# Optimization experiments

Hardware: AMD Instinct MI355X
Metric: run time of the kernel (lower is better)

## Reference

```python
"""Hybrid interleaved decoder trunk: 4 post-norm (DeepNorm) layers with adaLN conditioning.

Layer i uses token mixer (i mod 2) alone: even layers use DeepSeek-V3-style multi-head latent
attention (low-rank q / kv latents, decoupled shared rotary key, causal softmax); odd layers use
the HGRN2 gated linear recurrence with state expansion (chunkwise form, learned per-layer forget-gate
lower bound that grows with depth, output gate). Every token mixer is followed by a dense SwiGLU FFN.
Each sub-layer: h = x*(1+scale)+shift ; x = LayerNorm(alpha*x + (1+gate)*sublayer(h)),
where (shift, scale, gate) = Linear(silu(c)).

Inputs : x (BATCH, SEQ, D_MODEL) float32, c (BATCH, D_MODEL) float32,
         positions (BATCH, SEQ) int32 absolute token positions (rotary), plus parameters.
Output : (BATCH, SEQ, D_MODEL).
"""
import jax, jax.numpy as jnp
from jax import lax

D_MODEL = 1024
BATCH = 16
SEQ = 2048
DEPTH = 4

N_MIXERS = 2
N_MLA = (DEPTH + 1) // 2
N_HGRN = DEPTH // 2

MLA_HEADS = 16
QK_NOPE = 64
QK_ROPE = 32
V_HEAD = 64
Q_LORA = 768
KV_LORA = 256
ROPE_THETA = 10000.0
Q_BLOCK = 128

HGRN_EXPAND = 128
HGRN_HEADS = D_MODEL // HGRN_EXPAND
HGRN_V = D_MODEL // HGRN_HEADS
HGRN_CHUNK = 64

D_FF = -(-8 * D_MODEL // (3 * 256)) * 256

ALPHA = (2.0 * DEPTH) ** 0.25
BETA = (8.0 * DEPTH) ** -0.25
LN_EPS = 1e-5
RMS_EPS = 1e-6


def layer_norm(x, g, b):
    xf = x.astype(jnp.float32)
    mu = jnp.mean(xf, -1, keepdims=True)
    var = jnp.mean(jnp.square(xf - mu), -1, keepdims=True)
    return ((xf - mu) * lax.rsqrt(var + LN_EPS) * g + b).astype(x.dtype)


def rms_norm(x, g):
    xf = x.astype(jnp.float32)
    ms = jnp.mean(jnp.square(xf), -1, keepdims=True)
    return (xf * lax.rsqrt(ms + RMS_EPS) * g).astype(x.dtype)


def rope_cos_sin(positions):
    inv_freq = ROPE_THETA ** (-jnp.arange(0, QK_ROPE, 2, dtype=jnp.float32) / QK_ROPE)
    ang = positions.astype(jnp.float32)[..., None] * inv_freq
    return jnp.cos(ang), jnp.sin(ang)


def apply_rope(x, cos, sin):
    x1, x2 = jnp.split(x.astype(jnp.float32), 2, axis=-1)
    return jnp.concatenate([x1 * cos - x2 * sin, x1 * sin + x2 * cos], -1).astype(x.dtype)


def causal_mla_attention(q_nope, q_rope, k_nope, k_rope, v):
    S = q_nope.shape[1]
    scale = (QK_NOPE + QK_ROPE) ** -0.5
    neg = jnp.finfo(jnp.float32).min
    outs = []
    for blk in range(S // Q_BLOCK):
        q0 = blk * Q_BLOCK
        kend = q0 + Q_BLOCK
        s = (jnp.einsum('bqhd,bkhd->bhqk', q_nope[:, q0:kend], k_nope[:, :kend])
             + jnp.einsum('bqhr,bkr->bhqk', q_rope[:, q0:kend], k_rope[:, :kend]))
        s = s.astype(jnp.float32) * scale
        mask = (q0 + jnp.arange(Q_BLOCK))[:, None] >= jnp.arange(kend)[None, :]
        p = jax.nn.softmax(jnp.where(mask, s, neg), axis=-1).astype(v.dtype)
        outs.append(jnp.einsum('bhqk,bkhd->bqhd', p, v[:, :kend]))
    return jnp.concatenate(outs, axis=1)


def mla(h, cos, sin, w_in, q_norm_g, w_qb, kv_norm_g, w_kvb, w_o):
    B, S, _ = h.shape
    proj = h @ w_in
    q_lat, kv_lat, k_rope = jnp.split(proj, [Q_LORA, Q_LORA + KV_LORA], axis=-1)
    q = (rms_norm(q_lat, q_norm_g) @ w_qb).reshape(B, S, MLA_HEADS, QK_NOPE + QK_ROPE)
    kv = (rms_norm(kv_lat, kv_norm_g) @ w_kvb).reshape(B, S, MLA_HEADS, QK_NOPE + V_HEAD)
    q_nope, q_rope = jnp.split(q, [QK_NOPE], axis=-1)
    k_nope, v = jnp.split(kv, [QK_NOPE], axis=-1)
    q_rope = apply_rope(q_rope, cos[:, :, None, :], sin[:, :, None, :])
    k_rope = apply_rope(k_rope, cos, sin)
    o = causal_mla_attention(q_nope, q_rope, k_nope, k_rope, v)
    return o.reshape(B, S, MLA_HEADS * V_HEAD) @ w_o


def chunk_gated_recurrence(q, k, v, log_f):
    B, S, H, K = q.shape
    V = v.shape[-1]
    C = HGRN_CHUNK
    N = S // C

    def to_chunks(t):
        return t.reshape(B, N, C, H, t.shape[-1]).transpose(1, 0, 3, 2, 4)

    causal = jnp.tril(jnp.ones((C, C), dtype=bool))[:, :, None]

    def step(state, inp):
        q_c, k_c, v_c, g_c = inp
        b = jnp.cumsum(g_c, axis=-2)
        diff = b[..., :, None, :] - b[..., None, :, :]
        decay = jnp.where(causal, jnp.exp(jnp.where(causal, diff, 0.0)), 0.0)
        attn = jnp.einsum('bhtk,bhsk,bhtsk->bhts', q_c, k_c, decay)
        o = (jnp.einsum('bhts,bhsv->bhtv', attn, v_c)
             + jnp.einsum('bhtk,bhkv->bhtv', q_c * jnp.exp(b), state))
        b_last = b[..., -1:, :]
        state = (jnp.exp(b_last[..., 0, :])[..., None] * state
                 + jnp.einsum('bhsk,bhsv->bhkv', k_c * jnp.exp(b_last - b), v_c))
        return state, o

    state0 = jnp.zeros((B, H, K, V), jnp.float32)
    _, o = lax.scan(step, state0, (to_chunks(q), to_chunks(k), to_chunks(v), to_chunks(log_f)))
    return o.transpose(1, 0, 3, 2, 4).reshape(B, S, H, V)


def hgrn2(h, lb, w_in, g_norm_g, w_o):
    B, S, _ = h.shape
    HK = HGRN_HEADS * HGRN_EXPAND
    HV = HGRN_HEADS * HGRN_V
    q, fx, i, g = jnp.split(h @ w_in, [HK, 2 * HK, 2 * HK + HV], axis=-1)
    q = jax.nn.silu(q.astype(jnp.float32)).reshape(B, S, HGRN_HEADS, HGRN_EXPAND)
    fx = fx.astype(jnp.float32).reshape(B, S, HGRN_HEADS, HGRN_EXPAND)
    lb = lb.astype(jnp.float32).reshape(HGRN_HEADS, HGRN_EXPAND)
    sig = jax.nn.sigmoid(fx)
    f = lb + (1.0 - lb) * sig
    log_f = jnp.log(f)
    k = 1.0 - f
    v = i.astype(jnp.float32).reshape(B, S, HGRN_HEADS, HGRN_V)
    o = chunk_gated_recurrence(q, k, v, log_f)
    o = rms_norm(o, g_norm_g).reshape(B, S, HV).astype(h.dtype)
    return (o * jax.nn.silu(g)) @ w_o


def swiglu(h, w_in, w_out):
    gate, up = jnp.split(h @ w_in, 2, axis=-1)
    return (jax.nn.silu(gate) * up) @ w_out


def ada_mod(c, w, b):
    mod = (jax.nn.silu(c) @ w + b)[:, None, :]
    shift, scale, gate = jnp.split(mod, 3, axis=-1)
    return shift, scale, gate


def _w(k, shape, fan_in, scale=1.0):
    return jax.random.normal(k, shape, jnp.float32) * (scale * fan_in ** -0.5)


def setup_inputs(seed: int = 0) -> dict:
    key = jax.random.key(seed)
    ks = jax.random.split(key, 24)
    D = D_MODEL
    x = jax.random.normal(ks[0], (BATCH, SEQ, D), jnp.float32)
    c = jax.random.normal(ks[1], (BATCH, D), jnp.float32)
    offsets = jax.random.randint(ks[2], (BATCH, 1), 0, 4096, dtype=jnp.int32)
    positions = offsets + jnp.arange(SEQ, dtype=jnp.int32)[None, :]
    mla_w_in = _w(ks[3], (N_MLA, D, Q_LORA + KV_LORA + QK_ROPE), D)
    mla_q_norm = 1.0 + 0.02 * jax.random.normal(ks[4], (N_MLA, Q_LORA), jnp.float32)
    mla_w_qb = _w(ks[5], (N_MLA, Q_LORA, MLA_HEADS * (QK_NOPE + QK_ROPE)), Q_LORA)
    mla_kv_norm = 1.0 + 0.02 * jax.random.normal(ks[6], (N_MLA, KV_LORA), jnp.float32)
    mla_w_kvb = _w(ks[7], (N_MLA, KV_LORA, MLA_HEADS * (QK_NOPE + V_HEAD)), KV_LORA)
    mla_w_o = _w(ks[8], (N_MLA, MLA_HEADS * V_HEAD, D), MLA_HEADS * V_HEAD, BETA)
    hgrn_lb = 0.5 * jax.random.normal(ks[9], (N_HGRN, HGRN_HEADS * HGRN_EXPAND), jnp.float32)
    hgrn_w_in = _w(ks[10], (N_HGRN, D, 2 * HGRN_HEADS * HGRN_EXPAND + HGRN_HEADS * HGRN_V + D), D)
    hgrn_g_norm = 1.0 + 0.02 * jax.random.normal(ks[11], (N_HGRN, HGRN_V), jnp.float32)
    hgrn_w_o = _w(ks[12], (N_HGRN, HGRN_HEADS * HGRN_V, D), HGRN_HEADS * HGRN_V, BETA)
    ffn_w_in = _w(ks[13], (DEPTH, D, 2 * D_FF), D)
    ffn_w_out = _w(ks[14], (DEPTH, D_FF, D), D_FF, BETA)
    ada_w = _w(ks[15], (DEPTH, 2, D, 3 * D), D, 0.1)
    ada_b = 0.01 * jax.random.normal(ks[16], (DEPTH, 2, 3 * D), jnp.float32)
    ln_g = 1.0 + 0.02 * jax.random.normal(ks[17], (DEPTH, 2, D), jnp.float32)
    ln_b = 0.01 * jax.random.normal(ks[18], (DEPTH, 2, D), jnp.float32)
    return {'x': x, 'c': c, 'positions': positions,
            'mla_w_in': mla_w_in, 'mla_q_norm': mla_q_norm, 'mla_w_qb': mla_w_qb,
            'mla_kv_norm': mla_kv_norm, 'mla_w_kvb': mla_w_kvb, 'mla_w_o': mla_w_o,
            'hgrn_lb': hgrn_lb, 'hgrn_w_in': hgrn_w_in, 'hgrn_g_norm': hgrn_g_norm, 'hgrn_w_o': hgrn_w_o,
            'ffn_w_in': ffn_w_in, 'ffn_w_out': ffn_w_out,
            'ada_w': ada_w, 'ada_b': ada_b, 'ln_g': ln_g, 'ln_b': ln_b}


def reference(x, c, positions, mla_w_in, mla_q_norm, mla_w_qb, mla_kv_norm, mla_w_kvb, mla_w_o,
              hgrn_lb, hgrn_w_in, hgrn_g_norm, hgrn_w_o, ffn_w_in, ffn_w_out,
              ada_w, ada_b, ln_g, ln_b):
    cos, sin = rope_cos_sin(positions)
    lb_soft = jax.nn.softmax(hgrn_lb.astype(jnp.float32), axis=0)
    lower_bounds = jnp.cumsum(lb_soft, axis=0) - lb_soft[0]
    for layer in range(DEPTH):
        j = layer // N_MIXERS
        shift, scale, gate = ada_mod(c, ada_w[layer, 0], ada_b[layer, 0])
        h = x * (1.0 + scale) + shift
        if layer % N_MIXERS == 0:
            y = mla(h, cos, sin, mla_w_in[j], mla_q_norm[j], mla_w_qb[j],
                    mla_kv_norm[j], mla_w_kvb[j], mla_w_o[j])
        else:
            y = hgrn2(h, lower_bounds[j], hgrn_w_in[j], hgrn_g_norm[j], hgrn_w_o[j])
        x = layer_norm(ALPHA * x + (1.0 + gate) * y, ln_g[layer, 0], ln_b[layer, 0])
        shift, scale, gate = ada_mod(c, ada_w[layer, 1], ada_b[layer, 1])
        h = x * (1.0 + scale) + shift
        y = swiglu(h, ffn_w_in[layer], ffn_w_out[layer])
        x = layer_norm(ALPHA * x + (1.0 + gate) * y, ln_g[layer, 1], ln_b[layer, 1])
    return x
```

## Files before the change

kernel.hip:

```cpp
#include <hip/hip_runtime.h>
#include <hip/hip_cooperative_groups.h>
#include <cstdio>
#include <cstdint>
#include <cmath>
namespace cg = cooperative_groups;

__device__ __forceinline__ int mk_tid() { int t = (int)threadIdx.x; asm volatile("" : "+v"(t)); return t; }
__device__ __forceinline__ int mk_bid() { int t = (int)blockIdx.x; asm volatile("" : "+s"(t)); return t; }
__device__ __forceinline__ int mk_grid() { int t = (int)gridDim.x; asm volatile("" : "+s"(t)); return t; }
namespace pg8 {
#define PG8_LAS __attribute__((address_space(3)))
typedef unsigned short bf16_t;
typedef short bf16x8 __attribute__((ext_vector_type(8)));
typedef float f32x4 __attribute__((ext_vector_type(4)));
typedef unsigned u32x4 __attribute__((ext_vector_type(4)));
constexpr int BM = 256, BK = 64, HALF = 128, HTB = HALF * BK * 2  , STAGE_BYTES = 8 * HTB, NXCD = 8, WGM = 8;

__host__ __device__ __forceinline__ int lds_byte(int r, int c) { const int st = (r >> 4) * 2 + (c >> 5), rr = r & 15, cc = c & 31, ob = rr * 64 + cc * 2; return st * 1024 + (ob ^ (((ob >> 9) & 1) << 5)); }
__host__ __device__ __forceinline__ void stage_rc(int b, int& R, int& C) { const int st = b / 1024, sb = b % 1024, swz = sb ^ (((sb >> 9) & 1) << 5); R = (st >> 1) * 16 + swz / 64; C = (st & 1) * 32 + (swz % 64) / 2; }
__host__ __device__ __forceinline__ int perm32(int rho) { const int n = rho >> 4, i = rho & 15; return 8 * (i >> 2) + 4 * n + (i & 3); }

struct Unit { int pm, pn; };
struct Gemm { const bf16_t* A; const bf16_t* Bt; int M, N, K; };

// ... 127 lines not shown
#undef PG8_WAIT_V
#undef PG8_WAIT_L
#undef PG8_BAR
#undef PG8_SCHED
}
}

#define LAS __attribute__((address_space(3)))
typedef unsigned short bf16_t;
typedef short bf16x8 __attribute__((ext_vector_type(8)));
typedef short bf16x4 __attribute__((ext_vector_type(4)));
typedef float f32x4 __attribute__((ext_vector_type(4)));
typedef float f32x16 __attribute__((ext_vector_type(16)));
typedef unsigned u32x4 __attribute__((ext_vector_type(4)));
typedef unsigned u32x2 __attribute__((ext_vector_type(2)));

constexpr int M_TOK = 32768, DM = 1024, SEQ = 2048, NB = 16;
constexpr int FF = 2816;
constexpr float ALPHA = 1.681792830507429f;
constexpr float LN_EPS = 1e-5f, RMS_EPS = 1e-6f;
constexpr float QSCALE = 0.10206207261596575f * 1.4426950408889634f;

constexpr size_t MiB = 1u << 20;
constexpr size_t WS_MOD = 0, WS_LB = 3 * MiB / 2, WS_TAB = 2 * MiB;
constexpr size_t W_MWIN = 6 * MiB, W_MWQB = 11 * MiB, W_MWKVB = 31 * MiB / 2, W_MWO = 35 * MiB / 2, W_HWIN = 43 * MiB / 2, W_HWO = 75 * MiB / 2,
                 W_FWIN = 83 * MiB / 2, W_FWOUT = 171 * MiB / 2;
constexpr size_t WS_H = 108 * MiB, WS_R = 172 * MiB;
constexpr size_t R_T = WS_R, R_PROJ = WS_R, R_Q = WS_R, R_LATQ = WS_R + 132 * MiB, R_LATKV = WS_R + 180 * MiB, R_O = WS_R + 132 * MiB,
                 R_KR = WS_R + 196 * MiB, R_KN = WS_R + 198 * MiB, R_VT = WS_R + 262 * MiB;
constexpr size_t R_QS = WS_R, R_LOGF = WS_R + 64 * MiB, R_VV = WS_R + 192 * MiB, R_GS = WS_R + 256 * MiB;
constexpr size_t WS_END = WS_R + 326 * MiB;
constexpr int LDS_BYTES = 131072 + 64;
constexpr size_t WS_BAR = WS_LB + 65536;

struct Params {
    const float* x; const float* c; const int* pos;
    const float* mla_qn; const float* mla_kvn; const float* hgrn_lb; const float* hgrn_gn;
    const float* ada_w; const float* ada_b; const float* ln_g; const float* ln_b;
    float* X; unsigned char* ws;
    const float* wsrc[8];
    float invf[16];
    int ph_lo, ph_hi;
};
typedef const __attribute__((address_space(4))) Params* ParamsPtr;
struct WType { int K, N, layers, mode; size_t dst; int drows; };
constexpr WType WT[8] = {
    {1024, 1056, 2, 0, W_MWIN, 1280}, {768, 1536, 2, 0, W_MWQB, 1536}, {256, 2048, 2, 2, W_MWKVB, 2048}, {1024, 1024, 2, 0, W_MWO, 1024},
    {1024, 4096, 2, 0, W_HWIN, 4096}, {1024, 1024, 2, 0, W_HWO, 1024}, {1024, 5632, 4, 1, W_FWIN, 5632}, {2816, 1024, 4, 0, W_FWOUT, 1024} };
constexpr int wt_items(int t) { return (WT[t].K / 64) * (WT[t].N / 32); }
constexpr int wt_total() { int s = 0; for (int t = 0; t < 8; ++t) s += wt_items(t) * WT[t].layers; return s; }

__device__ __forceinline__ unsigned pk2(float lo, float hi) { unsigned r; asm volatile("v_cvt_pk_bf16_f32 %0, %1, %2" : "=v"(r) : "v"(lo), "v"(hi)); return r; }
__device__ __forceinline__ float bf2f(unsigned short h) { return __uint_as_float((unsigned)h << 16); }
__device__ __forceinline__ float wave_sum(float v) {
#pragma unroll
    for (int o = 1; o < 64; o <<= 1) v += __shfl_xor(v, o);
    return v;
}
__device__ __forceinline__ float fast_rcp(float x) { return __builtin_amdgcn_rcpf(x); }
__device__ __forceinline__ float sigmoidf_(float x) { return fast_rcp(1.f + __expf(-x)); }
__device__ __forceinline__ float siluf_(float x) { return x * sigmoidf_(x); }
__device__ __forceinline__ int crow(int r, int hi) { return (r & 3) + 8 * (r >> 2) + 4 * hi; }
__device__ __forceinline__ f32x16 mfma32(bf16x8 a, bf16x8 b, f32x16 c) { return __builtin_amdgcn_mfma_f32_32x32x16_bf16(a, b, c, 0, 0, 0); }

struct EpiProj {
    static constexpr bool PERM = false, AFTER_DRAIN = false;
// ... 33 lines not shown
    }
};
struct EpiBf16 {
    static constexpr bool PERM = true, AFTER_DRAIN = false;
    bf16_t* O; int ldc;
    __device__ __forceinline__ void operator()(const pg8::f32x4 (&acc)[2][2][4][2], const pg8::Unit& u, int wr, int wc, int fr, int fq) const {
        const int row0 = u.pm * 256 + wr * 64 + fr, col0 = u.pn * 256 + wc * 32 + 8 * fq;
#pragma unroll
        for (int ai = 0; ai < 2; ++ai)
#pragma unroll
            for (int m = 0; m < 4; ++m) { bf16_t* rp = O + (size_t)(row0 + ai * 128 + m * 16) * ldc + col0;
#pragma unroll
                for (int bj = 0; bj < 2; ++bj) { const f32x4 a0 = acc[ai][bj][m][0], a1 = acc[ai][bj][m][1];
                    u32x4 w; w.x = pk2(a0[0], a0[1]); w.y = pk2(a0[2], a0[3]); w.z = pk2(a1[0], a1[1]); w.w = pk2(a1[2], a1[3]); *(u32x4*)(rp + bj * 128) = w; } }
    }
};
struct EpiVT {
    static constexpr bool PERM = true, AFTER_DRAIN = false;
    bf16_t* VT;
    __device__ __forceinline__ void operator()(const pg8::f32x4 (&acc)[2][2][4][2], const pg8::Unit& u, int wr, int wc, int fr, int fq) const {
        const int row0 = u.pm * 256 + wr * 64 + fr, tok0 = u.pn * 256 + wc * 32 + 8 * fq;
        bf16_t* base = VT + (size_t)(tok0 >> 11) * (1024 * 2048) + (tok0 & 2047);
#pragma unroll
        for (int ai = 0; ai < 2; ++ai)
#pragma unroll
            for (int m = 0; m < 4; ++m) { bf16_t* rp = base + (size_t)(row0 + ai * 128 + m * 16) * 2048;
#pragma unroll
                for (int bj = 0; bj < 2; ++bj) { const f32x4 a0 = acc[ai][bj][m][0], a1 = acc[ai][bj][m][1];
                    u32x4 w; w.x = pk2(a0[0], a0[1]); w.y = pk2(a0[2], a0[3]); w.z = pk2(a1[0], a1[1]); w.w = pk2(a1[2], a1[3]); *(u32x4*)(rp + bj * 128) = w; } }
    }
};
struct EpiResid {
    static constexpr bool PERM = false, AFTER_DRAIN = false;
    float* X; const float* modrow;
    __device__ __forceinline__ void operator()(const pg8::f32x4 (&acc)[2][2][4][2], const pg8::Unit& u, int wr, int wc, int fr, int fq) const {
        const int row0 = u.pm * 256 + wr * 64 + fr, col0 = u.pn * 256 + wc * 32 + 4 * fq;
        const int b = (u.pm * 256) >> 11; const float* gp = modrow + (size_t)b * 3072 + 2048 + col0;
        f32x4 gt[2][2];
#pragma unroll
        for (int bj = 0; bj < 2; ++bj)
#pragma unroll
            for (int n = 0; n < 2; ++n) gt[bj][n] = *(const f32x4*)(gp + bj * 128 + n * 16) + 1.0f;
#pragma unroll
        for (int ai = 0; ai < 2; ++ai)
#pragma unroll
            for (int m = 0; m < 4; ++m) { float* rp = X + (size_t)(row0 + ai * 128 + m * 16) * 1024 + col0;
#pragma unroll
                for (int bj = 0; bj < 2; ++bj)
#pragma unroll
                    for (int n = 0; n < 2; ++n) { f32x4* xp = (f32x4*)(rp + bj * 128 + n * 16); const f32x4 xo = *xp; *xp = xo * ALPHA + gt[bj][n] * acc[ai][bj][m][n]; } }
    }
};
struct EpiSwiGLU {
    static constexpr bool PERM = true, AFTER_DRAIN = false;
    bf16_t* T;
    __device__ __forceinline__ void operator()(const pg8::f32x4 (&acc)[2][2][4][2], const pg8::Unit& u, int wr, int wc, int fr, int fq) const {
        const int row0 = u.pm * 256 + wr * 64 + fr, col0 = u.pn * 128 + wc * 32 + 8 * fq;
#pragma unroll
        for (int ai = 0; ai < 2; ++ai)
#pragma unroll
            for (int m = 0; m < 4; ++m) {
                const f32x4 g0 = acc[ai][0][m][0], g1 = acc[ai][0][m][1], u0 = acc[ai][1][m][0], u1 = acc[ai][1][m][1];
                u32x4 w;
                w.x = pk2(siluf_(g0[0]) * u0[0], siluf_(g0[1]) * u0[1]); w.y = pk2(siluf_(g0[2]) * u0[2], siluf_(g0[3]) * u0[3]);
                w.z = pk2(siluf_(g1[0]) * u1[0], siluf_(g1[1]) * u1[1]); w.w = pk2(siluf_(g1[2]) * u1[2], siluf_(g1[3]) * u1[3]);
                *(u32x4*)(T + (size_t)(row0 + ai * 128 + m * 16) * FF + col0) = w; }
    }
};
struct EpiHgrnIn {
    static constexpr bool PERM = true, AFTER_DRAIN = false;
    bf16_t* QS; float* LOGF; const float* lb;
    __device__ __forceinline__ void operator()(const pg8::f32x4 (&acc)[2][2][4][2], const pg8::Unit& u, int wr, int wc, int fr, int fq) const {
        const int row0 = u.pm * 256 + wr * 64 + fr, region = u.pn >> 2, col0 = (u.pn & 3) * 256 + wc * 32 + 8 * fq;
        if (region == 1) {
#pragma unroll
            for (int bj = 0; bj < 2; ++bj) { const f32x4 l0 = *(const f32x4*)(lb + col0 + bj * 128), l1 = *(const f32x4*)(lb + col0 + bj * 128 + 4);
#pragma unroll
                for (int ai = 0; ai < 2; ++ai)
#pragma unroll
                    for (int m = 0; m < 4; ++m) { float* op = LOGF + (size_t)(row0 + ai * 128 + m * 16) * 1024 + col0 + bj * 128;
                        const f32x4 a0 = acc[ai][bj][m][0], a1 = acc[ai][bj][m][1]; f32x4 r0, r1;
#pragma unroll
                        for (int e = 0; e < 4; ++e) { r0[e] = __logf(l0[e] + (1.f - l0[e]) * sigmoidf_(a0[e])); r1[e] = __logf(l1[e] + (1.f - l1[e]) * sigmoidf_(a1[e])); }
// ... 142 lines not shown
    {
        float* TAB = (float*)(p.ws + WS_TAB);
        for (int gi = mk_bid() * 512 + tid; gi < M_TOK * 16; gi += G * 512) {
            const int m = gi >> 4, i = gi & 15; const float ang = (float)p.pos[m] * p.invf[i];
            const double r = (double)ang, q = rint(r * 0.63661977236758134308), t = fma(-q, 1.57079632679489661923, r), t2 = t * t;
            const double s = t * (1.0 + t2 * (-1.0 / 6 + t2 * (1.0 / 120 + t2 * (-1.0 / 5040 + t2 * (1.0 / 362880 + t2 * (-1.0 / 39916800 + t2 * (1.0 / 6227020800.0)))))));
            const double c = 1.0 + t2 * (-0.5 + t2 * (1.0 / 24 + t2 * (-1.0 / 720 + t2 * (1.0 / 40320 + t2 * (-1.0 / 3628800 + t2 * (1.0 / 479001600.0))))));
            const int qi = ((int)q) & 3; double cc, ss;
            if (qi == 0) { cc = c; ss = s; } else if (qi == 1) { cc = -s; ss = c; } else if (qi == 2) { cc = -c; ss = -s; } else { cc = s; ss = -c; }
            TAB[(size_t)m * 32 + i] = (float)cc; TAB[(size_t)m * 32 + 16 + i] = (float)ss; }
    }
    {
        for (int gi = mk_bid() * 512 + tid; gi < 2 * 224 * 128; gi += G * 512) { const int l = gi / (224 * 128), r = gi % (224 * 128);
            *(u32x4*)(p.ws + W_MWIN + (size_t)l * 1280 * 1024 * 2 + (size_t)1056 * 1024 * 2 + (size_t)r * 16) = (u32x4){0u, 0u, 0u, 0u}; }
    }
    __syncthreads();
    {
        LAS float* scr = (LAS float*)(lds + wave * 8448);
        const int gw = mk_bid() * 8 + wave, NGW = G * 8;
        for (int it = gw; it < wt_total(); it += NGW) {
            int r = it;
#pragma unroll
            for (int t = 0; t < 8; ++t) {
                const int ni = wt_items(t) * WT[t].layers;
                if (r >= 0 && r < ni) { const int l = r / wt_items(t), item = r % wt_items(t);
                    transpose_item(p.wsrc[t] + (size_t)l * WT[t].K * WT[t].N, (bf16_t*)(p.ws + WT[t].dst) + (size_t)l * WT[t].drows * WT[t].K, WT[t].K, WT[t].N, WT[t].mode, item, scr, lane); }
                r -= ni;
            }
        }
    }
}

#undef p
__device__ __forceinline__ void norm_phase(const float* src, float* dst, bool do_ln, const float* g, const float* bta, bool do_h, const float* modrow, bf16_t* H) {
    const int tid_ = mk_tid(), lane = tid_ & 63, wave = __builtin_amdgcn_readfirstlane(tid_ >> 6); const int gw = mk_bid() * 8 + wave, NGW = mk_grid() * 8;
    for (int m = gw; m < M_TOK; m += NGW) {
        const int b = m >> 11; const f32x4* xr = (const f32x4*)(src + (size_t)m * 1024) + lane;
        f32x4 v[4];
#pragma unroll
        for (int j = 0; j < 4; ++j) v[j] = xr[64 * j];
        if (do_ln) {
            float s = 0.f;
#pragma unroll
            for (int j = 0; j < 4; ++j) s += (v[j][0] + v[j][1]) + (v[j][2] + v[j][3]);
            const float mean = wave_sum(s) * (1.f / 1024.f); float s2 = 0.f;
#pragma unroll
            for (int j = 0; j < 4; ++j) { v[j] = v[j] - mean; s2 += (v[j][0] * v[j][0] + v[j][1] * v[j][1]) + (v[j][2] * v[j][2] + v[j][3] * v[j][3]); }
            const float rstd = 1.0f / sqrtf(wave_sum(s2) * (1.f / 1024.f) + LN_EPS);
#pragma unroll
            for (int j = 0; j < 4; ++j) { const f32x4 gg = *((const f32x4*)g + lane + 64 * j), bb = *((const f32x4*)bta + lane + 64 * j); v[j] = v[j] * rstd * gg + bb; }
        }
        if (do_ln || src != dst) { f32x4* xo = (f32x4*)(dst + (size_t)m * 1024) + lane;
#pragma unroll
            for (int j = 0; j < 4; ++j) xo[64 * j] = v[j]; }
        if (do_h) { const f32x4* sh = (const f32x4*)(modrow + (size_t)b * 3072) + lane; const f32x4* sc = (const f32x4*)(modrow + (size_t)b * 3072 + 1024) + lane;
            u32x2* ho = (u32x2*)(H + (size_t)m * 1024) + lane;
#pragma unroll
            for (int j = 0; j < 4; ++j) { const f32x4 h = v[j] * (sc[64 * j] + 1.0f) + sh[64 * j]; u32x2 w; w.x = pk2(h[0], h[1]); w.y = pk2(h[2], h[3]); ho[64 * j] = w; } }
    }
}

__device__ __forceinline__ void latnorm_phase(const float* PROJ, const float* qn, const float* kvn, const float* tab, bf16_t* LATQ, bf16_t* LATKV, bf16_t* KR) {
    const int tid_ = mk_tid(), lane = tid_ & 63, wave = __builtin_amdgcn_readfirstlane(tid_ >> 6); const int gw = mk_bid() * 8 + wave, NGW = mk_grid() * 8;
    for (int m = gw; m < M_TOK; m += NGW) {
        const float* pr = PROJ + (size_t)m * 1056;
        f32x4 v[3]; float s = 0.f;
#pragma unroll
        for (int j = 0; j < 3; ++j) { v[j] = *((const f32x4*)pr + lane + 64 * j); s += (v[j][0] * v[j][0] + v[j][1] * v[j][1]) + (v[j][2] * v[j][2] + v[j][3] * v[j][3]); }
        const f32x4 kv = *((const f32x4*)(pr + 768) + lane); const float s2 = (kv[0] * kv[0] + kv[1] * kv[1]) + (kv[2] * kv[2] + kv[3] * kv[3]);
        const float rq = 1.0f / sqrtf(wave_sum(s) * (1.f / 768.f) + RMS_EPS), rkv = 1.0f / sqrtf(wave_sum(s2) * (1.f / 256.f) + RMS_EPS);
#pragma unroll
        for (int j = 0; j < 3; ++j) { const f32x4 gg = *((const f32x4*)qn + lane + 64 * j); const f32x4 o = v[j] * rq * gg; u32x2 w; w.x = pk2(o[0], o[1]); w.y = pk2(o[2], o[3]);
            *((u32x2*)(LATQ + (size_t)m * 768) + lane + 64 * j) = w; }
        { const f32x4 gg = *((const f32x4*)kvn + lane); const f32x4 o = kv * rkv * gg; u32x2 w; w.x = pk2(o[0], o[1]); w.y = pk2(o[2], o[3]); *((u32x2*)(LATKV + (size_t)m * 256) + lane) = w; }
        if (lane < 16) { const float x1 = pr[1024 + lane], x2 = pr[1040 + lane], cs = tab[(size_t)m * 32 + lane], sn = tab[(size_t)m * 32 + 16 + lane];
            const unsigned w = pk2(x1 * cs - x2 * sn, x1 * sn + x2 * cs); KR[(size_t)m * 32 + lane] = (bf16_t)(w & 0xffff); KR[(size_t)m * 32 + 16 + lane] = (bf16_t)(w >> 16); }
    }
}

__device__ __forceinline__ void attn_phase(LAS unsigned char* lds, const bf16_t* Q, const bf16_t* KN, const bf16_t* KR, const bf16_t* VT, bf16_t* O) {
    constexpr int KPB = 208, VPB = 144, KSB = 64 * KPB, VSB = 64 * VPB;
    const int tid = mk_tid(), lane = tid & 63, wave = __builtin_amdgcn_readfirstlane(tid >> 6), q = lane & 31, g = lane >> 5;
    const unsigned kn_dst = (tid >> 3) * KPB + (tid & 7) * 16, kr_dst = (tid >> 2) * KPB + 128 + (tid & 3) * 16, vt_dst = 2 * KSB + (tid >> 3) * VPB + (tid & 7) * 16;
    for (int bh = mk_bid(); bh < 256; bh += mk_grid()) {
        const int b = bh >> 4, h = bh & 15;
// ... 60 lines not shown
                }
                if (more) { const unsigned bo = (cur ^ 1) * KSB, vo = (cur ^ 1) * VSB;
                    *(LAS u32x4*)(lds + bo + kn_dst) = rk; *(LAS u32x4*)(lds + vo + vt_dst) = rv; if (tid < 256) *(LAS u32x4*)(lds + bo + kr_dst) = rr; }
                __syncthreads();
            }
            const float lt = lrow + __shfl_xor(lrow, 32), inv = 1.0f / lt;
            bf16_t* op = O + (size_t)(b * 2048 + r0 + q) * 1024 + h * 64 + 4 * g;
#pragma unroll
            for (int qd = 0; qd < 4; ++qd) {
                u32x2 w0, w1; w0.x = pk2(o0[4 * qd] * inv, o0[4 * qd + 1] * inv); w0.y = pk2(o0[4 * qd + 2] * inv, o0[4 * qd + 3] * inv);
                w1.x = pk2(o1[4 * qd] * inv, o1[4 * qd + 1] * inv); w1.y = pk2(o1[4 * qd + 2] * inv, o1[4 * qd + 3] * inv);
                *(u32x2*)(op + 8 * qd) = w0; *(u32x2*)(op + 32 + 8 * qd) = w1; }
        }
    }
}

__device__ __forceinline__ void hgrn_phase(LAS unsigned char* lds, const bf16_t* QS, const float* LOGF, const bf16_t* VV, const bf16_t* GS, const float* gn, bf16_t* OG) {
    constexpr int QP = 0, KPN = 8704, KPT = 17408, VTT = 27648, SST = 37888, OPART = 72704, GSUM = 106496, ELAST = 108544;
    const int tid = mk_tid(), lane = tid & 63, wave = __builtin_amdgcn_readfirstlane(tid >> 6), q = lane & 31, g = lane >> 5;
    const int ch = tid & 127, tg = tid >> 7, vb = wave & 3, kh = wave >> 2;
    const int dt = tid >> 4, dpart = tid & 15;
    for (int bh = mk_bid(); bh < 128; bh += mk_grid()) {
        const int b = bh >> 3, hh = bh & 7;
        __syncthreads();
        f32x16 st0, st1;
#pragma unroll
        for (int i = 0; i < 16; ++i) { st0[i] = 0.f; st1[i] = 0.f; }
        const size_t ebase = (size_t)(b * 2048 + 8 * tg) * 1024 + hh * 128 + ch;
        const size_t dbase = (size_t)(b * 2048 + dt) * 1024 + hh * 128 + 8 * dpart;
        f32x4 gn0 = *(const f32x4*)(gn + 8 * dpart), gn1 = *(const f32x4*)(gn + 8 * dpart + 4);
        float lf[8]; unsigned short qs[8], vv[8];
#pragma unroll
        for (int i = 0; i < 8; ++i) { lf[i] = LOGF[ebase + (size_t)i * 1024]; qs[i] = QS[ebase + (size_t)i * 1024]; vv[i] = VV[ebase + (size_t)i * 1024]; }
#pragma unroll 1
        for (int c = 0; c < 64; ++c) {
            float cs[8]; cs[0] = lf[0];
#pragma unroll
            for (int i = 1; i < 8; ++i) cs[i] = cs[i - 1] + lf[i];
            *(LAS float*)(lds + GSUM + (tg * 128 + ch) * 4) = cs[7];
            __syncthreads();
            float off = 0.f, tot = 0.f;
#pragma unroll
            for (int t = 0; t < 4; ++t) { const float gs_ = *(const LAS float*)(lds + GSUM + (t * 128 + ch) * 4); if (t < tg) off += gs_; tot += gs_; }
            {
                unsigned kt[4], vt[4];
#pragma unroll
                for (int i = 0; i < 8; i += 2) {
                    const float b0 = off + cs[i], b1 = off + cs[i + 1];
                    const float q0 = bf2f(qs[i]) * __expf(b0), q1 = bf2f(qs[i + 1]) * __expf(b1);
                    const float k0 = (1.f - __expf(lf[i])) * __expf(-b0), k1 = (1.f - __expf(lf[i + 1])) * __expf(-b1);
                    const unsigned qw = pk2(q0, q1), kw = pk2(k0, k1);
                    *(LAS unsigned short*)(lds + QP + (8 * tg + i) * 272 + ch * 2) = (unsigned short)(qw & 0xffff);
                    *(LAS unsigned short*)(lds + QP + (8 * tg + i + 1) * 272 + ch * 2) = (unsigned short)(qw >> 16);
                    *(LAS unsigned short*)(lds + KPN + (8 * tg + i) * 272 + ch * 2) = (unsigned short)(kw & 0xffff);
                    *(LAS unsigned short*)(lds + KPN + (8 * tg + i + 1) * 272 + ch * 2) = (unsigned short)(kw >> 16);
                    kt[i >> 1] = kw; vt[i >> 1] = (unsigned)vv[i] | ((unsigned)vv[i + 1] << 16);
                }
                *(LAS u32x4*)(lds + KPT + ch * 80 + tg * 16) = (u32x4){kt[0], kt[1], kt[2], kt[3]};
                *(LAS u32x4*)(lds + VTT + ch * 80 + tg * 16) = (u32x4){vt[0], vt[1], vt[2], vt[3]};
                if (tg == 3) *(LAS float*)(lds + ELAST + ch * 4) = __expf(tot);
            }
#pragma unroll
            for (int qd = 0; qd < 4; ++qd) {
                u32x2 w0, w1; w0.x = pk2(st0[4 * qd], st0[4 * qd + 1]); w0.y = pk2(st0[4 * qd + 2], st0[4 * qd + 3]); w1.x = pk2(st1[4 * qd], st1[4 * qd + 1]); w1.y = pk2(st1[4 * qd + 2], st1[4 * qd + 3]);
                *(LAS u32x2*)(lds + SST + (32 * vb + q) * 272 + (32 * (2 * kh) + 8 * qd + 4 * g) * 2) = w0;
                *(LAS u32x2*)(lds + SST + (32 * vb + q) * 272 + (32 * (2 * kh + 1) + 8 * qd + 4 * g) * 2) = w1; }
            __syncthreads();
            if (c + 1 < 64) { const size_t e2 = ebase + (size_t)(c + 1) * 32 * 1024;
#pragma unroll
                for (int i = 0; i < 8; ++i) { lf[i] = LOGF[e2 + (size_t)i * 1024]; qs[i] = QS[e2 + (size_t)i * 1024]; vv[i] = VV[e2 + (size_t)i * 1024]; } }
            const u32x4 gsv = *(const u32x4*)(GS + dbase + (size_t)c * 32 * 1024);
            {
                f32x16 oT;
#pragma unroll
                for (int i = 0; i < 16; ++i) oT[i] = 0.f;
#pragma unroll
                for (int ks = 0; ks < 4; ++ks) { const int k0 = (64 * kh + 16 * ks + 8 * g) * 2;
                    oT = mfma32(*(const LAS bf16x8*)(lds + SST + (32 * vb + q) * 272 + k0), *(const LAS bf16x8*)(lds + QP + q * 272 + k0), oT); }
                if (kh == 0) {
                    f32x16 aT;
#pragma unroll
                    for (int i = 0; i < 16; ++i) aT[i] = 0.f;
#pragma unroll
                    for (int ks = 0; ks < 8; ++ks) { const int k0 = (16 * ks + 8 * g) * 2;
                        aT = mfma32(*(const LAS bf16x8*)(lds + KPN + q * 272 + k0), *(const LAS bf16x8*)(lds + QP + q * 272 + k0), aT); }
#pragma unroll
                    for (int i = 0; i < 16; ++i) { const int s = (i & 3) + 8 * (i >> 2) + 4 * g; if (s > q) aT[i] = 0.f; }
#pragma unroll
                    for (int t2 = 0; t2 < 2; ++t2) {
                        u32x4 pw; pw.x = pk2(aT[8 * t2 + 0], aT[8 * t2 + 1]); pw.y = pk2(aT[8 * t2 + 2], aT[8 * t2 + 3]); pw.z = pk2(aT[8 * t2 + 4], aT[8 * t2 + 5]); pw.w = pk2(aT[8 * t2 + 6], aT[8 * t2 + 7]);
                        const int so = (16 * t2 + 4 * g) * 2;
                        const u32x2 lo = *(const LAS u32x2*)(lds + VTT + (32 * vb + q) * 80 + so), hi = *(const LAS u32x2*)(lds + VTT + (32 * vb + q) * 80 + so + 16);
                        const u32x4 av = (u32x4){lo.x, lo.y, hi.x, hi.y};
                        oT = mfma32(__builtin_bit_cast(bf16x8, av), __builtin_bit_cast(bf16x8, pw), oT); }
                }
#pragma unroll
                for (int qd = 0; qd < 4; ++qd) *(LAS f32x4*)(lds + OPART + kh * 16896 + q * 528 + (32 * vb + 8 * qd + 4 * g) * 4) = (f32x4){oT[4 * qd], oT[4 * qd + 1], oT[4 * qd + 2], oT[4 * qd + 3]};
            }
#pragma unroll
            for (int t2 = 0; t2 < 2; ++t2) { const int so = (16 * t2 + 8 * g) * 2; const bf16x8 bv = *(const LAS bf16x8*)(lds + VTT + (32 * vb + q) * 80 + so);
                st0 = mfma32(*(const LAS bf16x8*)(lds + KPT + (32 * (2 * kh) + q) * 80 + so), bv, st0);
                st1 = mfma32(*(const LAS bf16x8*)(lds + KPT + (32 * (2 * kh + 1) + q) * 80 + so), bv, st1); }
#pragma unroll
            for (int qd = 0; qd < 4; ++qd) { const f32x4 e0 = *(const LAS f32x4*)(lds + ELAST + (32 * (2 * kh) + 8 * qd + 4 * g) * 4), e1 = *(const LAS f32x4*)(lds + ELAST + (32 * (2 * kh + 1) + 8 * qd + 4 * g) * 4);
// ... 18 lines not shown
    }
}

constexpr int N_PHASES = 34;
template <class Epi>
__device__ __forceinline__ void run_gemm(LAS unsigned char* lds, const bf16_t* A, const bf16_t* Bt, int N, int K, const Epi& E) {
    asm volatile("" : "+s"(K), "+s"(N));
    pg8::Gemm g{A, Bt, M_TOK, N, K}; pg8::StaticOrder S; S.init(M_TOK, N, mk_grid(), mk_bid());
    pg8::gemm_phase<Epi, pg8::StaticOrder, true, true>((PG8_LAS unsigned char*)lds, g, S, E);
}

template <class Epi>
__device__ __forceinline__ void run_gemm_t(LAS unsigned char* lds, const bf16_t* A, const bf16_t* Bt, int K, const Epi& E) {
    asm volatile("" : "+s"(K));
    pg8::Gemm g{A, Bt, 1024, M_TOK, K}; pg8::StaticOrder S; S.init(1024, M_TOK, mk_grid(), mk_bid());
    pg8::gemm_phase<Epi, pg8::StaticOrder, true, true>((PG8_LAS unsigned char*)lds, g, S, E);
}

__global__ void __launch_bounds__(512, 2) fwd_megakernel(Params p) {
    extern __shared__ __attribute__((aligned(16))) unsigned char lds_raw[];
    LAS unsigned char* lds = (LAS unsigned char*)lds_raw;
    cg::grid_group grid = cg::this_grid();
    const int ph_lo = p.ph_lo, ph_hi = p.ph_hi;
    if (mk_tid() < 16) ((volatile LAS unsigned*)(lds + 131072))[mk_tid()] = 0u;
    __syncthreads();
    const XcdBarrier bar = xcd_barrier_post((unsigned*)(p.ws + WS_BAR), (volatile LAS unsigned*)(lds + 131072));
#pragma unroll 1
    for (int ph = ph_lo; ph < ph_hi; ++ph) {
        unsigned long long kptr = (unsigned long long)__builtin_amdgcn_kernarg_segment_ptr(); asm volatile("" : "+s"(kptr));
        const ParamsPtr pp = (ParamsPtr)kptr;
#define p (*pp)
        unsigned char* ws = p.ws;
        float* MOD = (float*)(ws + WS_MOD); const float* TAB = (const float*)(ws + WS_TAB); const float* LB = (const float*)(ws + WS_LB);
        bf16_t* H = (bf16_t*)(ws + WS_H);
        int kind, layer = 0;
        if (ph == 0) kind = 0; else if (ph == 1) kind = 1;
        else { const int qq = ph - 2, pair = qq >> 4, r = qq & 15;
            if (r < 9) { layer = 2 * pair; kind = (r < 6) ? 2 + r : 8 + (r - 6); if (r == 5) kind = 7; }
            else { layer = 2 * pair + 1; const int r2 = r - 9; kind = (r2 == 0) ? 11 : (r2 == 1) ? 12 : (r2 == 2) ? 6 : (r2 == 3) ? 7 : 8 + (r2 - 4); } }
        const int j = layer >> 1;
        switch (kind) {
        case 0: prologue_phase(pp, lds); break;
        case 1: norm_phase(p.x, p.X, false, nullptr, nullptr, true, MOD, H); break;
        case 2: { EpiProj E{(float*)(ws + R_PROJ), 1056, 1056}; run_gemm(lds, H, (const bf16_t*)(ws + W_MWIN) + (size_t)j * 1280 * 1024, 1280, 1024, E); } break;
        case 3: latnorm_phase((const float*)(ws + R_PROJ), p.mla_qn + j * 768, p.mla_kvn + j * 256, TAB, (bf16_t*)(ws + R_LATQ), (bf16_t*)(ws + R_LATKV), (bf16_t*)(ws + R_KR)); break;
        case 4: { EpiQ Eq{(bf16_t*)(ws + R_Q), TAB}; run_gemm(lds, (const bf16_t*)(ws + R_LATQ), (const bf16_t*)(ws + W_MWQB) + (size_t)j * 1536 * 768, 1536, 768, Eq);
                  const bf16_t* Wkv = (const bf16_t*)(ws + W_MWKVB) + (size_t)j * 2048 * 256;
                  EpiBf16 Ek{(bf16_t*)(ws + R_KN), 1024}; run_gemm(lds, (const bf16_t*)(ws + R_LATKV), Wkv, 1024, 256, Ek);
                  EpiVT Ev{(bf16_t*)(ws + R_VT)}; run_gemm_t(lds, Wkv + (size_t)1024 * 256, (const bf16_t*)(ws + R_LATKV), 256, Ev); } break;
        case 5:
#if defined(PROBE_DUP_ATTN)
            attn_phase(lds, (const bf16_t*)(ws + R_Q), (const bf16_t*)(ws + R_KN), (const bf16_t*)(ws + R_KR), (const bf16_t*)(ws + R_VT), (bf16_t*)(ws + R_O));
#endif
            attn_phase(lds, (const bf16_t*)(ws + R_Q), (const bf16_t*)(ws + R_KN), (const bf16_t*)(ws + R_KR), (const bf16_t*)(ws + R_VT), (bf16_t*)(ws + R_O)); break;
        case 6: { const bool mla = (layer & 1) == 0; EpiResid E{p.X, MOD + (size_t)(2 * layer) * 16 * 3072};
                  const bf16_t* A = mla ? (const bf16_t*)(ws + R_O) : (const bf16_t*)H;
                  const bf16_t* Bt = mla ? (const bf16_t*)(ws + W_MWO) + (size_t)j * 1024 * 1024 : (const bf16_t*)(ws + W_HWO) + (size_t)j * 1024 * 1024;
                  run_gemm(lds, A, Bt, 1024, 1024, E); } break;
        case 7: norm_phase(p.X, p.X, true, p.ln_g + (size_t)(2 * layer) * 1024, p.ln_b + (size_t)(2 * layer) * 1024, true, MOD + (size_t)(2 * layer + 1) * 16 * 3072, H); break;
        case 8: { EpiSwiGLU E{(bf16_t*)(ws + R_T)}; run_gemm(lds, H, (const bf16_t*)(ws + W_FWIN) + (size_t)layer * 5632 * 1024, 5632, 1024, E); } break;
        case 9: { EpiResid E{p.X, MOD + (size_t)(2 * layer + 1) * 16 * 3072}; run_gemm(lds, (const bf16_t*)(ws + R_T), (const bf16_t*)(ws + W_FWOUT) + (size_t)layer * 1024 * FF, 1024, FF, E); } break;
        case 10: norm_phase(p.X, p.X, true, p.ln_g + (size_t)(2 * layer + 1) * 1024, p.ln_b + (size_t)(2 * layer + 1) * 1024, layer < 3, MOD + (size_t)(2 * layer + 2) * 16 * 3072, H); break;
        case 11: { EpiHgrnIn E{(bf16_t*)(ws + R_QS), (float*)(ws + R_LOGF), LB + j * 1024};
                   run_gemm(lds, H, (const bf16_t*)(ws + W_HWIN) + (size_t)j * 4096 * 1024, 4096, 1024, E); } break;
        case 12:
#if defined(PROBE_DUP_REC)
            hgrn_phase(lds, (const bf16_t*)(ws + R_QS), (const float*)(ws + R_LOGF), (const bf16_t*)(ws + R_VV), (const bf16_t*)(ws + R_GS), p.hgrn_gn + j * 128, H);
#endif
            hgrn_phase(lds, (const bf16_t*)(ws + R_QS), (const float*)(ws + R_LOGF), (const bf16_t*)(ws + R_VV), (const bf16_t*)(ws + R_GS), p.hgrn_gn + j * 128, H); break;
        default: break;
        }
        if (ph + 1 < ph_hi) { if (ph == ph_lo) grid.sync(); else xcd_barrier(bar); }
#if defined(PROBE_DUP_SYNC)
        if (ph + 1 < ph_hi) { xcd_barrier(bar); xcd_barrier(bar); xcd_barrier(bar); xcd_barrier(bar); }
#endif
#undef p
    }
}

#ifndef MK_MULTI
#define MK_MULTI 0
#endif
extern "C" void kernel_launch(void* const* d_in, const int* in_sizes, int n_in, void* d_out, int out_size, void* d_ws, size_t ws_size, hipStream_t stream) {
    static int grid = 0;
    if (grid == 0) {
        if (n_in != 19 || out_size != M_TOK * DM || ws_size < WS_END) { fprintf(stderr, "kernel_launch: unexpected sizes: n_in %d out %d ws %zu (need %zu)\n", n_in, out_size, ws_size, (size_t)WS_END); grid = -1; return; }
        int dev = 0, cus = 0, per_cu = 0;
        hipGetDevice(&dev); hipDeviceGetAttribute(&cus, hipDeviceAttributeMultiprocessorCount, dev);
        if (hipFuncSetAttribute((const void*)fwd_megakernel, hipFuncAttributeMaxDynamicSharedMemorySize, LDS_BYTES) != hipSuccess) { fprintf(stderr, "kernel_launch: hipFuncSetAttribute failed\n"); grid = -1; return; }
        hipOccupancyMaxActiveBlocksPerMultiprocessor(&per_cu, (const void*)fwd_megakernel, 512, LDS_BYTES);
        (void)hipGetLastError();
        if (per_cu < 1) per_cu = 1;
        grid = cus * 1;
        fprintf(stderr, "kernel_launch: cus %d per_cu %d grid %d\n", cus, per_cu, grid);
    }
// ... 20 lines not shown
```

Baseline: 6.003 ms.

## Defer LayerNorm apply into residual GEMM epilogue via saved row stats

The norm phases now store only per-row mean and rstd, and write the normalized X only at the final layer. The following residual GEMM epilogue applies the pending LayerNorm (or reads raw input x for layer 0) before adding the gated sublayer output. This removes one full fp32 write of X per norm phase. The change also prefetches the HGRN gate vector one chunk ahead and adds several probe duplication macros. It adds per-element normalize arithmetic and gamma/beta loads in the epilogue.

```diff
diff --git a/kernel.hip b/kernel.hip
--- a/kernel.hip
+++ b/kernel.hip
@@ -183,6 +183,7 @@
 constexpr size_t WS_END = WS_R + 326 * MiB;
 constexpr int LDS_BYTES = 131072 + 64;
 constexpr size_t WS_BAR = WS_LB + 65536;
+constexpr size_t WS_RS = WS_LB + 131072;
 
 struct Params {
     const float* x; const float* c; const int* pos;
@@ -282,23 +283,26 @@
 };
 struct EpiResid {
     static constexpr bool PERM = false, AFTER_DRAIN = false;
-    float* X; const float* modrow;
+    const float* Xin; float* Xout; const float* modrow; const float* RS; const float* g; const float* bta; int raw;
     __device__ __forceinline__ void operator()(const pg8::f32x4 (&acc)[2][2][4][2], const pg8::Unit& u, int wr, int wc, int fr, int fq) const {
         const int row0 = u.pm * 256 + wr * 64 + fr, col0 = u.pn * 256 + wc * 32 + 4 * fq;
         const int b = (u.pm * 256) >> 11; const float* gp = modrow + (size_t)b * 3072 + 2048 + col0;
-        f32x4 gt[2][2];
 #pragma unroll
         for (int bj = 0; bj < 2; ++bj)
 #pragma unroll
-            for (int n = 0; n < 2; ++n) gt[bj][n] = *(const f32x4*)(gp + bj * 128 + n * 16) + 1.0f;
-#pragma unroll
-        for (int ai = 0; ai < 2; ++ai)
-#pragma unroll
-            for (int m = 0; m < 4; ++m) { float* rp = X + (size_t)(row0 + ai * 128 + m * 16) * 1024 + col0;
-#pragma unroll
-                for (int bj = 0; bj < 2; ++bj)
-#pragma unroll
-                    for (int n = 0; n < 2; ++n) { f32x4* xp = (f32x4*)(rp + bj * 128 + n * 16); const f32x4 xo = *xp; *xp = xo * ALPHA + gt[bj][n] * acc[ai][bj][m][n]; } }
+            for (int n = 0; n < 2; ++n) {
+                const int c = col0 + bj * 128 + n * 16;
+                const f32x4 gt = *(const f32x4*)(gp + bj * 128 + n * 16) + 1.0f;
+                f32x4 g4 = (f32x4){1.f, 1.f, 1.f, 1.f}, b4 = (f32x4){0.f, 0.f, 0.f, 0.f};
+                if (!raw) { g4 = *(const f32x4*)(g + c); b4 = *(const f32x4*)(bta + c); }
+#pragma unroll
+                for (int ai = 0; ai < 2; ++ai)
+#pragma unroll
+                    for (int m = 0; m < 4; ++m) { const int row = row0 + ai * 128 + m * 16;
+                        f32x4 xo = *(const f32x4*)(Xin + (size_t)row * 1024 + c);
+                        if (!raw) { const float mean = RS[2 * row], rstd = RS[2 * row + 1]; xo = (xo - mean) * rstd * g4 + b4; }
+                        *(f32x4*)(Xout + (size_t)row * 1024 + c) = xo * ALPHA + gt * acc[ai][bj][m][n]; }
+            }
     }
 };
 struct EpiSwiGLU {
@@ -507,7 +511,7 @@
 }
 
 #undef p
-__device__ __forceinline__ void norm_phase(const float* src, float* dst, bool do_ln, const float* g, const float* bta, bool do_h, const float* modrow, bf16_t* H) {
+__device__ __forceinline__ void norm_phase(const float* src, float* dst, bool do_ln, bool write_x, const float* g, const float* bta, float* RS, bool do_h, const float* modrow, bf16_t* H) {
     const int tid_ = mk_tid(), lane = tid_ & 63, wave = __builtin_amdgcn_readfirstlane(tid_ >> 6); const int gw = mk_bid() * 8 + wave, NGW = mk_grid() * 8;
     for (int m = gw; m < M_TOK; m += NGW) {
         const int b = m >> 11; const f32x4* xr = (const f32x4*)(src + (size_t)m * 1024) + lane;
@@ -522,10 +526,11 @@
 #pragma unroll
             for (int j = 0; j < 4; ++j) { v[j] = v[j] - mean; s2 += (v[j][0] * v[j][0] + v[j][1] * v[j][1]) + (v[j][2] * v[j][2] + v[j][3] * v[j][3]); }
             const float rstd = 1.0f / sqrtf(wave_sum(s2) * (1.f / 1024.f) + LN_EPS);
+            if (lane == 0) { RS[2 * m] = mean; RS[2 * m + 1] = rstd; }
 #pragma unroll
             for (int j = 0; j < 4; ++j) { const f32x4 gg = *((const f32x4*)g + lane + 64 * j), bb = *((const f32x4*)bta + lane + 64 * j); v[j] = v[j] * rstd * gg + bb; }
         }
-        if (do_ln || src != dst) { f32x4* xo = (f32x4*)(dst + (size_t)m * 1024) + lane;
+        if (write_x) { f32x4* xo = (f32x4*)(dst + (size_t)m * 1024) + lane;
 #pragma unroll
             for (int j = 0; j < 4; ++j) xo[64 * j] = v[j]; }
         if (do_h) { const f32x4* sh = (const f32x4*)(modrow + (size_t)b * 3072) + lane; const f32x4* sc = (const f32x4*)(modrow + (size_t)b * 3072 + 1024) + lane;
@@ -652,6 +657,7 @@
         float lf[8]; unsigned short qs[8], vv[8];
 #pragma unroll
         for (int i = 0; i < 8; ++i) { lf[i] = LOGF[ebase + (size_t)i * 1024]; qs[i] = QS[ebase + (size_t)i * 1024]; vv[i] = VV[ebase + (size_t)i * 1024]; }
+        u32x4 gsv_next = *(const u32x4*)(GS + dbase);
 #pragma unroll 1
         for (int c = 0; c < 64; ++c) {
             float cs[8]; cs[0] = lf[0];
@@ -686,10 +692,11 @@
                 *(LAS u32x2*)(lds + SST + (32 * vb + q) * 272 + (32 * (2 * kh) + 8 * qd + 4 * g) * 2) = w0;
                 *(LAS u32x2*)(lds + SST + (32 * vb + q) * 272 + (32 * (2 * kh + 1) + 8 * qd + 4 * g) * 2) = w1; }
             __syncthreads();
+            const u32x4 gsv = gsv_next;
             if (c + 1 < 64) { const size_t e2 = ebase + (size_t)(c + 1) * 32 * 1024;
+                gsv_next = *(const u32x4*)(GS + dbase + (size_t)(c + 1) * 32 * 1024);
 #pragma unroll
                 for (int i = 0; i < 8; ++i) { lf[i] = LOGF[e2 + (size_t)i * 1024]; qs[i] = QS[e2 + (size_t)i * 1024]; vv[i] = VV[e2 + (size_t)i * 1024]; } }
-            const u32x4 gsv = *(const u32x4*)(GS + dbase + (size_t)c * 32 * 1024);
             {
                 f32x16 oT;
 #pragma unroll
@@ -774,7 +781,7 @@
 #define p (*pp)
         unsigned char* ws = p.ws;
         float* MOD = (float*)(ws + WS_MOD); const float* TAB = (const float*)(ws + WS_TAB); const float* LB = (const float*)(ws + WS_LB);
-        bf16_t* H = (bf16_t*)(ws + WS_H);
+        bf16_t* H = (bf16_t*)(ws + WS_H); float* RS = (float*)(ws + WS_RS);
         int kind, layer = 0;
         if (ph == 0) kind = 0; else if (ph == 1) kind = 1;
         else { const int qq = ph - 2, pair = qq >> 4, r = qq & 15;
@@ -782,8 +789,16 @@
             else { layer = 2 * pair + 1; const int r2 = r - 9; kind = (r2 == 0) ? 11 : (r2 == 1) ? 12 : (r2 == 2) ? 6 : (r2 == 3) ? 7 : 8 + (r2 - 4); } }
         const int j = layer >> 1;
         switch (kind) {
-        case 0: prologue_phase(pp, lds); break;
-        case 1: norm_phase(p.x, p.X, false, nullptr, nullptr, true, MOD, H); break;
+        case 0:
+#if defined(PROBE_DUP_PRO)
+            prologue_phase(pp, lds); __syncthreads();
+#endif
+            prologue_phase(pp, lds); break;
+        case 1:
+#if defined(PROBE_DUP_NORM0)
+            norm_phase(p.x, p.X, false, false, nullptr, nullptr, RS, true, MOD, H); norm_phase(p.x, p.X, false, false, nullptr, nullptr, RS, true, MOD, H); norm_phase(p.x, p.X, false, false, nullptr, nullptr, RS, true, MOD, H); norm_phase(p.x, p.X, false, false, nullptr, nullptr, RS, true, MOD, H);
+#endif
+            norm_phase(p.x, p.X, false, false, nullptr, nullptr, RS, true, MOD, H); break;
         case 2: { EpiProj E{(float*)(ws + R_PROJ), 1056, 1056}; run_gemm(lds, H, (const bf16_t*)(ws + W_MWIN) + (size_t)j * 1280 * 1024, 1280, 1024, E); } break;
         case 3: latnorm_phase((const float*)(ws + R_PROJ), p.mla_qn + j * 768, p.mla_kvn + j * 256, TAB, (bf16_t*)(ws + R_LATQ), (bf16_t*)(ws + R_LATKV), (bf16_t*)(ws + R_KR)); break;
         case 4: { EpiQ Eq{(bf16_t*)(ws + R_Q), TAB}; run_gemm(lds, (const bf16_t*)(ws + R_LATQ), (const bf16_t*)(ws + W_MWQB) + (size_t)j * 1536 * 768, 1536, 768, Eq);
@@ -795,14 +810,19 @@
             attn_phase(lds, (const bf16_t*)(ws + R_Q), (const bf16_t*)(ws + R_KN), (const bf16_t*)(ws + R_KR), (const bf16_t*)(ws + R_VT), (bf16_t*)(ws + R_O));
 #endif
             attn_phase(lds, (const bf16_t*)(ws + R_Q), (const bf16_t*)(ws + R_KN), (const bf16_t*)(ws + R_KR), (const bf16_t*)(ws + R_VT), (bf16_t*)(ws + R_O)); break;
-        case 6: { const bool mla = (layer & 1) == 0; EpiResid E{p.X, MOD + (size_t)(2 * layer) * 16 * 3072};
+        case 6: { const bool mla = (layer & 1) == 0; const int pl = layer > 0 ? 2 * layer - 1 : 0;
+                  EpiResid E{layer == 0 ? p.x : (const float*)p.X, p.X, MOD + (size_t)(2 * layer) * 16 * 3072, RS, p.ln_g + (size_t)pl * 1024, p.ln_b + (size_t)pl * 1024, layer == 0 ? 1 : 0};
                   const bf16_t* A = mla ? (const bf16_t*)(ws + R_O) : (const bf16_t*)H;
                   const bf16_t* Bt = mla ? (const bf16_t*)(ws + W_MWO) + (size_t)j * 1024 * 1024 : (const bf16_t*)(ws + W_HWO) + (size_t)j * 1024 * 1024;
                   run_gemm(lds, A, Bt, 1024, 1024, E); } break;
-        case 7: norm_phase(p.X, p.X, true, p.ln_g + (size_t)(2 * layer) * 1024, p.ln_b + (size_t)(2 * layer) * 1024, true, MOD + (size_t)(2 * layer + 1) * 16 * 3072, H); break;
-        case 8: { EpiSwiGLU E{(bf16_t*)(ws + R_T)}; run_gemm(lds, H, (const bf16_t*)(ws + W_FWIN) + (size_t)layer * 5632 * 1024, 5632, 1024, E); } break;
-        case 9: { EpiResid E{p.X, MOD + (size_t)(2 * layer + 1) * 16 * 3072}; run_gemm(lds, (const bf16_t*)(ws + R_T), (const bf16_t*)(ws + W_FWOUT) + (size_t)layer * 1024 * FF, 1024, FF, E); } break;
-        case 10: norm_phase(p.X, p.X, true, p.ln_g + (size_t)(2 * layer + 1) * 1024, p.ln_b + (size_t)(2 * layer + 1) * 1024, layer < 3, MOD + (size_t)(2 * layer + 2) * 16 * 3072, H); break;
+        case 7: norm_phase(p.X, p.X, true, false, p.ln_g + (size_t)(2 * layer) * 1024, p.ln_b + (size_t)(2 * layer) * 1024, RS, true, MOD + (size_t)(2 * layer + 1) * 16 * 3072, H); break;
+        case 8: { EpiSwiGLU E{(bf16_t*)(ws + R_T)};
+#if defined(PROBE_DUP_G4)
+            run_gemm(lds, H, (const bf16_t*)(ws + W_FWIN) + (size_t)layer * 5632 * 1024, 5632, 1024, E);
+#endif
+            run_gemm(lds, H, (const bf16_t*)(ws + W_FWIN) + (size_t)layer * 5632 * 1024, 5632, 1024, E); } break;
+        case 9: { EpiResid E{p.X, p.X, MOD + (size_t)(2 * layer + 1) * 16 * 3072, RS, p.ln_g + (size_t)(2 * layer) * 1024, p.ln_b + (size_t)(2 * layer) * 1024, 0}; run_gemm(lds, (const bf16_t*)(ws + R_T), (const bf16_t*)(ws + W_FWOUT) + (size_t)layer * 1024 * FF, 1024, FF, E); } break;
+        case 10: norm_phase(p.X, p.X, true, layer == 3, p.ln_g + (size_t)(2 * layer + 1) * 1024, p.ln_b + (size_t)(2 * layer + 1) * 1024, RS, layer < 3, MOD + (size_t)(2 * layer + 2) * 16 * 3072, H); break;
         case 11: { EpiHgrnIn E{(bf16_t*)(ws + R_QS), (float*)(ws + R_LOGF), LB + j * 1024};
                    run_gemm(lds, H, (const bf16_t*)(ws + W_HWIN) + (size_t)j * 4096 * 1024, 4096, 1024, E); } break;
         case 12:
```

Result: no change. 5.955 ms (-0.8%).
